# Performance work log

Measured on AMD Instinct MI355X. Metric: run time of the kernel, lower is better.

The kernel has to match this reference:

```python
"""Two layers of a conditioned hybrid decoder (parallel RG-LRU + chunked GLA branches merged by
learned sigmoid gates, then a SwiGLU FFN), for a prompt group and a sample group that share weights.

Inputs:
  x_prompt (BATCH, SEQ, D_MODEL), x_sample (DEC_BATCH, DEC_SEQ, D_MODEL)
  c_prompt (BATCH, D_MODEL), c_sample (DEC_BATCH, D_MODEL)   per-sequence conditioning vectors
  state_conv (DEPTH, DEC_BATCH, CONV_W-1, D_RNN)   last pre-conv rows of the RG-LRU branch
  state_lru  (DEPTH, DEC_BATCH, D_RNN)             RG-LRU hidden state
  state_gla  (DEPTH, DEC_BATCH, GLA_HEADS, GLA_DK, GLA_DV)  GLA matrix state
  weights stacked with a leading DEPTH axis, plus final_g (D_MODEL,)
Output tuple:
  (y_prompt (BATCH, SEQ, D_MODEL),
   y_sample (DEC_BATCH, DEC_SEQ, D_MODEL),
   new_conv_prompt (DEPTH, BATCH, CONV_W-1, D_RNN),
   new_lru_prompt  (DEPTH, BATCH, D_RNN),
   new_gla_prompt  (DEPTH, BATCH, GLA_HEADS, GLA_DK, GLA_DV),
   new_conv_sample (DEPTH, DEC_BATCH, CONV_W-1, D_RNN),
   new_lru_sample  (DEPTH, DEC_BATCH, D_RNN),
   new_gla_sample  (DEPTH, DEC_BATCH, GLA_HEADS, GLA_DK, GLA_DV))
"""
import jax, jax.numpy as jnp
from jax import lax
import numpy as np

D_MODEL = 1024
BATCH = 8
SEQ = 2048
DEPTH = 2
DEC_BATCH = 128
DEC_SEQ = 4

LRU_BW = 128
D_RNN = (4 * D_MODEL // 3) // LRU_BW * LRU_BW
LRU_BLOCKS = D_RNN // LRU_BW
CONV_W = 4
LRU_C = 8.0
GLA_HEADS = 4
GLA_DK_TOTAL = D_MODEL // 2
GLA_DV_TOTAL = D_MODEL
GLA_DK = GLA_DK_TOTAL // GLA_HEADS
GLA_DV = GLA_DV_TOTAL // GLA_HEADS
GLA_RANK = 16
GLA_TAU = 16.0
GLA_CHUNK = 16
D_FF = ((8 * D_MODEL // 3 + 255) // 256) * 256
EPS = 1e-6
IN_SIZES = (D_RNN, D_RNN, GLA_DK_TOTAL, GLA_DK_TOTAL, GLA_DV_TOTAL, GLA_DV_TOTAL, GLA_RANK, D_MODEL, D_MODEL)
N_IN = sum(IN_SIZES)


def _rmsnorm(x, g):
    xf = x.astype(jnp.float32)
    return xf * lax.rsqrt(jnp.mean(xf * xf, axis=-1, keepdims=True) + EPS) * g.astype(jnp.float32)


def _lin_combine(e1, e2):
    a1, b1 = e1
    a2, b2 = e2
    return a1 * a2, a2 * b1 + b2


def _causal_conv(u, buf, w, b):
    xa = jnp.concatenate([buf.astype(jnp.float32), u], axis=1)
    T = u.shape[1]
    out = b.astype(jnp.float32)
    for i in range(CONV_W):
        out = out + xa[:, i:i + T] * w[i].astype(jnp.float32)
    return out, xa[:, -(CONV_W - 1):]


def _rg_lru(xc, h0, wa, ba, wx, bx, lam):
    B, T, _ = xc.shape
    xb = xc.reshape(B, T, LRU_BLOCKS, LRU_BW)
    r = jax.nn.sigmoid(jnp.einsum('btnw,nwv->btnv', xb, wa.astype(jnp.float32)).reshape(B, T, D_RNN) + ba)
    i = jax.nn.sigmoid(jnp.einsum('btnw,nwv->btnv', xb, wx.astype(jnp.float32)).reshape(B, T, D_RNN) + bx)
    log_a = -LRU_C * jax.nn.softplus(-lam.astype(jnp.float32)) * r
    a = jnp.exp(log_a)
    b = jnp.sqrt(-jnp.expm1(2.0 * log_a)) * (i * xc)
    b = b.at[:, 0].add(a[:, 0] * h0.astype(jnp.float32))
    _, h = lax.associative_scan(_lin_combine, (a, b), axis=1)
    return h, h[:, -1]


def _gla_chunked(q, k, v, g, S0):
    B, T, H, K = q.shape
    V = v.shape[-1]
    C = min(GLA_CHUNK, T)
    n = -(-T // C)
    pad = n * C - T

    def blocks(z):
        z = jnp.pad(z, ((0, 0), (0, pad), (0, 0), (0, 0)))
        return z.reshape(B, n, C, H, z.shape[-1]).transpose(1, 0, 3, 2, 4)

    mask = jnp.tril(jnp.ones((C, C), dtype=bool))[:, :, None]

    def step(S, inp):
        qc, kc, vc, gc = inp
        bc = jnp.cumsum(gc, axis=2)
        decay = jnp.exp(jnp.where(mask, bc[:, :, :, None, :] - bc[:, :, None, :, :], -jnp.inf))
        att = jnp.einsum('bhik,bhjk,bhijk->bhij', qc, kc, decay)
        o = jnp.einsum('bhij,bhjv->bhiv', att, vc) + jnp.einsum('bhik,bhkv->bhiv', qc * jnp.exp(bc), S)
        b_last = bc[:, :, -1:, :]
        S = jnp.exp(b_last[:, :, 0, :])[..., None] * S + jnp.einsum('bhjk,bhjv->bhkv', kc * jnp.exp(b_last - bc), vc)
        return S, o

    S_T, o = lax.scan(step, S0.astype(jnp.float32), (blocks(q), blocks(k), blocks(v), blocks(g)))
    o = o.transpose(1, 0, 3, 2, 4).reshape(B, n * C, H, V)[:, :T]
    return o, S_T


def _layer(x, c, conv_buf, h0, S0, norm1_g, norm2_g, ada_w, ada_b, w_in, conv_w, conv_b,
           lru_wa, lru_ba, lru_wx, lru_bx, lru_lambda, gla_wa2, gla_ba, gla_norm_g,
           proj_a, proj_b, w_out, ffn_w1, ffn_w2):
    B, T, _ = x.shape
    mod = jax.nn.silu(c.astype(jnp.float32)) @ ada_w + ada_b
    sh1, sc1, gt1, sh2, sc2, gt2 = jnp.split(mod[:, None, :], 6, axis=-1)
    h = _rmsnorm(x, norm1_g) * (1.0 + sc1) + sh1
    u = h @ w_in
    idx = [int(s) for s in np.cumsum(IN_SIZES)[:-1]]
    u_x, u_g, u_q, u_k, u_v, u_r, u_lr, u_ga, u_gb = jnp.split(u, idx, axis=-1)
    xc, new_conv = _causal_conv(u_x, conv_buf, conv_w, conv_b)
    h_lru, h_T = _rg_lru(xc, h0, lru_wa, lru_ba, lru_wx, lru_bx, lru_lambda)
    y_a = h_lru * jax.nn.gelu(u_g)
    q = u_q.reshape(B, T, GLA_HEADS, GLA_DK) * (GLA_DK ** -0.5)
    k = u_k.reshape(B, T, GLA_HEADS, GLA_DK)
    v = u_v.reshape(B, T, GLA_HEADS, GLA_DV)
    g = (jax.nn.log_sigmoid(u_lr @ gla_wa2 + gla_ba) / GLA_TAU).reshape(B, T, GLA_HEADS, GLA_DK)
    o, S_T = _gla_chunked(q, k, v, g, S0)
    o = o * lax.rsqrt(jnp.mean(o * o, axis=-1, keepdims=True) + EPS) * gla_norm_g.reshape(GLA_HEADS, GLA_DV)
    y_b = o.reshape(B, T, GLA_DV_TOTAL) * jax.nn.silu(u_r)
    m = jax.nn.sigmoid(u_ga) * (y_a @ proj_a) + jax.nn.sigmoid(u_gb) * (y_b @ proj_b)
    x = (x + gt1 * (m @ w_out)).astype(x.dtype)
    h2 = _rmsnorm(x, norm2_g) * (1.0 + sc2) + sh2
    f1, f2 = jnp.split(h2 @ ffn_w1, 2, axis=-1)
    x = (x + gt2 * ((jax.nn.silu(f1) * f2) @ ffn_w2)).astype(x.dtype)
    return x, new_conv.astype(x.dtype), h_T.astype(x.dtype), S_T.astype(x.dtype)


def setup_inputs(seed: int = 0) -> dict:
    key = jax.random.key(seed)
    ks = jax.random.split(key, 32)
    nrm = jax.random.normal
    D = D_MODEL
    u = jax.random.uniform(ks[20], (DEPTH, D_RNN), minval=0.9, maxval=0.999)
    s = u ** (1.0 / LRU_C)
    lru_lambda = jnp.log(s) - jnp.log1p(-s)
    return {
        "x_prompt": nrm(ks[0], (BATCH, SEQ, D)),
        "x_sample": nrm(ks[1], (DEC_BATCH, DEC_SEQ, D)),
        "c_prompt": nrm(ks[2], (BATCH, D)),
        "c_sample": nrm(ks[3], (DEC_BATCH, D)),
        "state_conv": nrm(ks[4], (DEPTH, DEC_BATCH, CONV_W - 1, D_RNN)) * 0.5,
        "state_lru": nrm(ks[5], (DEPTH, DEC_BATCH, D_RNN)) * 0.5,
        "state_gla": nrm(ks[6], (DEPTH, DEC_BATCH, GLA_HEADS, GLA_DK, GLA_DV)) * 0.3,
        "norm1_g": 1.0 + 0.05 * nrm(ks[7], (DEPTH, D)),
        "norm2_g": 1.0 + 0.05 * nrm(ks[8], (DEPTH, D)),
        "ada_w": nrm(ks[9], (DEPTH, D, 6 * D)) * (0.3 * D ** -0.5),
        "ada_b": 0.05 * nrm(ks[10], (DEPTH, 6 * D)),
        "w_in": nrm(ks[11], (DEPTH, D, N_IN)) * D ** -0.5,
        "conv_w": nrm(ks[12], (DEPTH, CONV_W, D_RNN)) * CONV_W ** -0.5,
        "conv_b": 0.02 * nrm(ks[13], (DEPTH, D_RNN)),
        "lru_wa": nrm(ks[14], (DEPTH, LRU_BLOCKS, LRU_BW, LRU_BW)) * LRU_BW ** -0.5,
        "lru_ba": 0.02 * nrm(ks[15], (DEPTH, D_RNN)),
        "lru_wx": nrm(ks[16], (DEPTH, LRU_BLOCKS, LRU_BW, LRU_BW)) * LRU_BW ** -0.5,
        "lru_bx": 0.02 * nrm(ks[17], (DEPTH, D_RNN)),
        "lru_lambda": lru_lambda,
        "gla_wa2": nrm(ks[18], (DEPTH, GLA_RANK, GLA_DK_TOTAL)) * GLA_RANK ** -0.5,
        "gla_ba": 1.0 + 0.1 * nrm(ks[19], (DEPTH, GLA_DK_TOTAL)),
        "gla_norm_g": 1.0 + 0.05 * nrm(ks[21], (DEPTH, GLA_DV_TOTAL)),
        "proj_a": nrm(ks[22], (DEPTH, D_RNN, D)) * D_RNN ** -0.5,
        "proj_b": nrm(ks[23], (DEPTH, GLA_DV_TOTAL, D)) * GLA_DV_TOTAL ** -0.5,
        "w_out": nrm(ks[24], (DEPTH, D, D)) * D ** -0.5,
        "ffn_w1": nrm(ks[25], (DEPTH, D, 2 * D_FF)) * D ** -0.5,
        "ffn_w2": nrm(ks[26], (DEPTH, D_FF, D)) * D_FF ** -0.5,
        "final_g": 1.0 + 0.05 * nrm(ks[27], (D,)),
    }


def reference(x_prompt, x_sample, c_prompt, c_sample, state_conv, state_lru, state_gla,
              norm1_g, norm2_g, ada_w, ada_b, w_in, conv_w, conv_b, lru_wa, lru_ba, lru_wx, lru_bx,
              lru_lambda, gla_wa2, gla_ba, gla_norm_g, proj_a, proj_b, w_out, ffn_w1, ffn_w2, final_g):
    Bp = x_prompt.shape[0]
    dt = x_prompt.dtype
    xp, xs = x_prompt, x_sample
    conv_p, lru_p, gla_p, conv_s, lru_s, gla_s = [], [], [], [], [], []
    for l in range(DEPTH):
        p = (norm1_g[l], norm2_g[l], ada_w[l], ada_b[l], w_in[l], conv_w[l], conv_b[l],
             lru_wa[l], lru_ba[l], lru_wx[l], lru_bx[l], lru_lambda[l], gla_wa2[l], gla_ba[l],
             gla_norm_g[l], proj_a[l], proj_b[l], w_out[l], ffn_w1[l], ffn_w2[l])
        xp, cb, hT, ST = _layer(xp, c_prompt,
                                jnp.zeros((Bp, CONV_W - 1, D_RNN), dt),
                                jnp.zeros((Bp, D_RNN), dt),
                                jnp.zeros((Bp, GLA_HEADS, GLA_DK, GLA_DV), dt), *p)
        conv_p.append(cb); lru_p.append(hT); gla_p.append(ST)
        xs, cb, hT, ST = _layer(xs, c_sample, state_conv[l], state_lru[l], state_gla[l], *p)
        conv_s.append(cb); lru_s.append(hT); gla_s.append(ST)
    y_prompt = _rmsnorm(xp, final_g).astype(x_prompt.dtype)
    y_sample = _rmsnorm(xs, final_g).astype(x_sample.dtype)
    return (y_prompt, y_sample, jnp.stack(conv_p), jnp.stack(lru_p), jnp.stack(gla_p),
            jnp.stack(conv_s), jnp.stack(lru_s), jnp.stack(gla_s))
```

## Files before the change

### kernel.hip

```cpp
#include <hip/hip_runtime.h>
#include <hip/hip_cooperative_groups.h>
#include <cstdio>
#include <cstdint>
namespace cg = cooperative_groups;

constexpr int D = 1024, MP = 16384, MS = 512, M = MP + MS, NB = 136, SEQ = 2048;
constexpr int DR = 1280, DKT = 512, DVT = 1024, DFF = 2816, NINP = 7936, NMOD = 6144;
constexpr int X0 = 0, G0 = 1280, Q0 = 2560, K0 = 3072, V0 = 3584, R0 = 4608, GA0 = 5632, GB0 = 6656, LR0 = 7680;
constexpr float EPS = 1e-6f;

namespace pg8 {
#define PG8_LAS __attribute__((address_space(3)))
typedef unsigned short bf16_t;
typedef short bf16x8 __attribute__((ext_vector_type(8)));
typedef float f32x4 __attribute__((ext_vector_type(4)));
typedef unsigned u32x4 __attribute__((ext_vector_type(4)));
constexpr int BM = 256, BK = 64, HALF = 128, HTB = HALF * BK * 2  , STAGE_BYTES = 8 * HTB, NXCD = 8, WGM = 8;

__host__ __device__ __forceinline__ int lds_byte(int r, int c) { const int st = (r >> 4) * 2 + (c >> 5), rr = r & 15, cc = c & 31, ob = rr * 64 + cc * 2; return st * 1024 + (ob ^ (((ob >> 9) & 1) << 5)); }
__host__ __device__ __forceinline__ void stage_rc(int b, int& R, int& C) { const int st = b / 1024, sb = b % 1024, swz = sb ^ (((sb >> 9) & 1) << 5); R = (st >> 1) * 16 + swz / 64; C = (st & 1) * 32 + (swz % 64) / 2; }
__host__ __device__ __forceinline__ int perm32(int rho) { const int n = rho >> 4, i = rho & 15; return 8 * (i >> 2) + 4 * n + (i & 3); }

struct Unit { int pm, pn; };
struct Gemm { const bf16_t* A; const bf16_t* Bt; int M, N, K, lda, ldb; };
// ... 333 lines not shown
        else { const f32x4 a = *(const f32x4*)(sc + col), b = *(const f32x4*)(sh + col); o = o * (a + 1.0f) + b;
            u32x2 w; w.x = cvtpk(o.x, o.y); w.y = cvtpk(o.z, o.w); *(u32x2*)(orow + col) = w; } }
}

struct ScanP { int l; };
typedef const float* fptr_t;
__device__ __forceinline__ fptr_t inp(int i) {
    const __attribute__((address_space(4))) unsigned char* kp = (const __attribute__((address_space(4))) unsigned char*)__builtin_amdgcn_kernarg_segment_ptr();
    asm volatile("" : "+s"(kp));
    return *(const __attribute__((address_space(4))) fptr_t*)(kp + 8 * i);
}
#define WSP ((unsigned char*)inp(29))
#define OUTP ((float*)inp(28))
__device__ __forceinline__ bf16 f2bf1(float x) { return (bf16)(cvtpk(x, 0.f) & 0xffffu); }
#define MFMA16(a, b, c) __builtin_amdgcn_mfma_f32_16x16x32_bf16((a), (b), (c), 0, 0, 0)

template <bool SAMPLE>
__device__ __forceinline__ void lru_item(LAS unsigned char* lds, const ScanP& P, int item, int dry = 0) {
    int tid_ = threadIdx.x; asm volatile("" : "+v"(tid_));
    const int tid = tid_, lane = tid & 63, w = __builtin_amdgcn_readfirstlane(tid >> 6), fr = lane & 15, fq = lane >> 4;
    const int n = item % 10, bb = item / 10;
    const int row0 = SAMPLE ? MP + bb * 64 : bb * SEQ;
    const int nch = SAMPLE ? 1 : SEQ / 64;
    LAS bf16* XC = (LAS bf16*)lds;
    const int l = P.l; bf16* const U = (bf16*)(WSP + WS_U);
    const bf16* wg = (const bf16*)(WSP + WS_WG + l * SZ_WG) + (size_t)n * 256 * 128;
    bf16x8 Bw[2][4];
#pragma unroll
    for (int nt = 0; nt < 2; ++nt)
#pragma unroll
// ... 32 lines not shown
                    uv[0] = bflo(q.x); uv[1] = bfhi(q.x); uv[2] = bflo(q.y); uv[3] = bfhi(q.y); uv[4] = bflo(q.z); uv[5] = bfhi(q.z); uv[6] = bflo(q.w); uv[7] = bfhi(q.w); }
                else if (from_u) { const u32x4 q = *(const u32x4*)(U + (size_t)(r0 + tl - d) * NINP + X0 + cch);
                    uv[0] = bflo(q.x); uv[1] = bfhi(q.x); uv[2] = bflo(q.y); uv[3] = bfhi(q.y); uv[4] = bflo(q.z); uv[5] = bfhi(q.z); uv[6] = bflo(q.w); uv[7] = bfhi(q.w); }
                else if (zero) {
#pragma unroll
                    for (int j = 0; j < 8; ++j) uv[j] = 0.f; }
                else { const int b = bb * 16 + (tl >> 2); const float* sp = st_conv + ((size_t)b * 3 + (3 + (tl & 3) - d)) * DR + cch;
                    const f32x4 s0 = *(const f32x4*)sp, s1 = *(const f32x4*)(sp + 4);
                    uv[0] = s0.x; uv[1] = s0.y; uv[2] = s0.z; uv[3] = s0.w; uv[4] = s1.x; uv[5] = s1.y; uv[6] = s1.z; uv[7] = s1.w; }
#pragma unroll
                for (int j = 0; j < 8; ++j) xc[j] += cw[3 - d][j] * uv[j];
            }
            u32x4 o; o.x = cvtpk(xc[0], xc[1]); o.y = cvtpk(xc[2], xc[3]); o.z = cvtpk(xc[4], xc[5]); o.w = cvtpk(xc[6], xc[7]);
            *(LAS u32x4*)(XC + tl * 136 + 8 * cg) = o;
        }
        __syncthreads();
        if (!SAMPLE && c + 1 < nch) LRU_LOADC(c + 1);
        bf16 gv[4][4];
#pragma unroll
        for (int mt = 0; mt < 4; ++mt)
#pragma unroll
            for (int e = 0; e < 4; ++e) gv[mt][e] = U[(size_t)(r0 + 16 * mt + 4 * fq + e) * NINP + G0 + ch];
        f32x4 acc[4][2];
#pragma unroll
        for (int mt = 0; mt < 4; ++mt) { acc[mt][0] = (f32x4){0.f, 0.f, 0.f, 0.f}; acc[mt][1] = (f32x4){0.f, 0.f, 0.f, 0.f};
#pragma unroll
            for (int ks = 0; ks < 4; ++ks) { const bf16x8 a = *(const LAS bf16x8*)(XC + (16 * mt + fr) * 136 + 32 * ks + 8 * fq);
                acc[mt][0] = MFMA16(a, Bw[0][ks], acc[mt][0]); acc[mt][1] = MFMA16(a, Bw[1][ks], acc[mt][1]); } }
#pragma unroll
        for (int mt = 0; mt < 4; ++mt) {
            float Pe[4], Qe[4];
// ... 6 lines not shown
            float hin;
            if (!SAMPLE) {
                float Pi = Pe[3], Qi = Qe[3];
                { const float Pp = bperm(lane - 16, Pi), Qp = bperm(lane - 16, Qi); if (fq >= 1) { Qi = Pi * Qp + Qi; Pi = Pi * Pp; } }
                { const float Pp = bperm(lane - 32, Pi), Qp = bperm(lane - 32, Qi); if (fq >= 2) { Qi = Pi * Qp + Qi; Pi = Pi * Pp; } }
                float Px = bperm(lane - 16, Pi), Qx = bperm(lane - 16, Qi); if (fq == 0) { Px = 1.f; Qx = 0.f; }
                hin = Px * hc + Qx;
            } else { hin = st_lru[(size_t)(bb * 16 + 4 * mt + fq) * DR + ch]; }
            float hv[4];
#pragma unroll
            for (int e = 0; e < 4; ++e) hv[e] = Pe[e] * hin + Qe[e];
            if (!SAMPLE) hc = bperm(48 + fr, hv[3]); else if (!dry) o_lru_s[(size_t)(bb * 16 + 4 * mt + fq) * DR + ch] = hv[3];
#pragma unroll
            for (int e = 0; e < 4; ++e) if (!dry || hv[e] == 1.2345e30f) U[(size_t)(r0 + 16 * mt + 4 * fq + e) * NINP + G0 + ch] = f2bf1(hv[e] * bf2f(gv[mt][e]));
        }
        __syncthreads();
    }
#undef LRU_LOADC
    if (dry) return;
    if (!SAMPLE) {
        if (fq == 0) (OUTP + O_LRUP + (size_t)l * 8 * DR)[(size_t)bb * DR + ch] = hc;
        if (tid < 384) { const int j = tid >> 7, cc = tid & 127; (OUTP + O_CONVP + (size_t)l * 8 * 3 * DR)[((size_t)bb * 3 + j) * DR + n * 128 + cc] = bf2f(U[(size_t)(row0 + SEQ - 3 + j) * NINP + X0 + n * 128 + cc]); }
    } else {
        for (int idx = tid; idx < 6144; idx += NTHR) { const int s = idx / 384, rem = idx % 384, j = rem >> 7, cc = rem & 127;
            (OUTP + O_CONVS + (size_t)l * 128 * 3 * DR)[((size_t)(bb * 16 + s) * 3 + j) * DR + n * 128 + cc] = bf2f(U[(size_t)(row0 + 4 * s + 1 + j) * NINP + X0 + n * 128 + cc]); }
    }
}

__device__ __forceinline__ void lru_half_item(LAS unsigned char* lds, int l, int item) {
    int tid_ = threadIdx.x; asm volatile("" : "+v"(tid_));
    const int tid = tid_, lane = tid & 63, w = __builtin_amdgcn_readfirstlane(tid >> 6), fr = lane & 15, fq = lane >> 4, ct = w & 3, rh = w >> 2;
// ... 27 lines not shown
    for (int c = 0; c < nch; ++c) {
        const int r0 = row0 + c * 64;
#pragma unroll
        for (int p = 0; p < 2; ++p) {
            const int tl = tt + 32 * p; float xc[8];
#pragma unroll
            for (int j = 0; j < 8; ++j) xc[j] = cb[j];
#pragma unroll
            for (int d = 0; d < 4; ++d) { const u32x4 q = uq[p][d];
                const float uv[8] = {bflo(q.x), bfhi(q.x), bflo(q.y), bfhi(q.y), bflo(q.z), bfhi(q.z), bflo(q.w), bfhi(q.w)};
#pragma unroll
                for (int j = 0; j < 8; ++j) xc[j] += cw[3 - d][j] * uv[j]; }
            u32x4 o; o.x = cvtpk(xc[0], xc[1]); o.y = cvtpk(xc[2], xc[3]); o.z = cvtpk(xc[4], xc[5]); o.w = cvtpk(xc[6], xc[7]);
            *(LAS u32x4*)(XC + tl * 136 + 8 * cg) = o;
        }
        __syncthreads();
        if (c + 1 < nch) LRU_LOADC(c + 1);
        bf16 gv[2][4];
#pragma unroll
        for (int mi = 0; mi < 2; ++mi)
#pragma unroll
            for (int e = 0; e < 4; ++e) gv[mi][e] = U[(size_t)(r0 + 32 * rh + 16 * mi + 4 * fq + e) * NINP + G0 + ch];
        f32x4 acc[2][2];
#pragma unroll
        for (int mi = 0; mi < 2; ++mi) { acc[mi][0] = (f32x4){0.f, 0.f, 0.f, 0.f}; acc[mi][1] = (f32x4){0.f, 0.f, 0.f, 0.f};
#pragma unroll
            for (int ks = 0; ks < 4; ++ks) { const bf16x8 a = *(const LAS bf16x8*)(XC + (32 * rh + 16 * mi + fr) * 136 + 32 * ks + 8 * fq);
                acc[mi][0] = MFMA16(a, Bw[0][ks], acc[mi][0]); acc[mi][1] = MFMA16(a, Bw[1][ks], acc[mi][1]); } }
        float Pe[2][4], Qe[2][4], Px[2], Qx[2], PT[2], QT[2];
#pragma unroll
        for (int mi = 0; mi < 2; ++mi) {
#pragma unroll
            for (int e = 0; e < 4; ++e) { const int tl = 32 * rh + 16 * mi + 4 * fq + e;
                const float r = fsigmoid(acc[mi][0][e] + ba), ii = fsigmoid(acc[mi][1][e] + bx), la = cl * r, a = fexp(la), x2 = 2.0f * la;
                const float om = (x2 > -0.1f) ? -x2 * (1.0f + x2 * (0.5f + x2 * (0.16666667f + x2 * 0.041666668f))) : 1.0f - a * a;
                const float xcv = bf2f(XC[tl * 136 + chl]), bv = __builtin_amdgcn_sqrtf(om) * ii * xcv;
                if (e == 0) { Pe[mi][0] = a; Qe[mi][0] = bv; } else { Pe[mi][e] = a * Pe[mi][e - 1]; Qe[mi][e] = a * Qe[mi][e - 1] + bv; } }
            float Pi = Pe[mi][3], Qi = Qe[mi][3];
            { const float Pp = bperm(lane - 16, Pi), Qp = bperm(lane - 16, Qi); if (fq >= 1) { Qi = Pi * Qp + Qi; Pi = Pi * Pp; } }
            { const float Pp = bperm(lane - 32, Pi), Qp = bperm(lane - 32, Qi); if (fq >= 2) { Qi = Pi * Qp + Qi; Pi = Pi * Pp; } }
            float px = bperm(lane - 16, Pi), qx = bperm(lane - 16, Qi); if (fq == 0) { px = 1.f; qx = 0.f; }
            Px[mi] = px; Qx[mi] = qx;
            PT[mi] = bperm(48 + fr, Pi); QT[mi] = bperm(48 + fr, Qi);
        }
        const float P32 = PT[1] * PT[0], Q32 = PT[1] * QT[0] + QT[1];
        float hs = 0.f;
        if (rh == 0) { hs = HC[16 * ct + fr]; if (fq == 0) HX[16 * ct + fr] = P32 * hs + Q32; }
        __syncthreads();
        if (rh == 1) { hs = HX[16 * ct + fr]; hlast = P32 * hs + Q32; if (fq == 0) HC[16 * ct + fr] = hlast; }
        const float hs1 = PT[0] * hs + QT[0];
#pragma unroll
        for (int mi = 0; mi < 2; ++mi) { const float hin = Px[mi] * (mi == 0 ? hs : hs1) + Qx[mi];
#pragma unroll
            for (int e = 0; e < 4; ++e) U[(size_t)(r0 + 32 * rh + 16 * mi + 4 * fq + e) * NINP + G0 + ch] = f2bf1((Pe[mi][e] * hin + Qe[mi][e]) * bf2f(gv[mi][e])); }
    }
#undef LRU_LOADC
    if (rh == 1 && fq == 0) (OUTP + O_LRUP + (size_t)l * 8 * DR)[(size_t)bb * DR + ch] = hlast;
    if (tid < 192) { const int j = tid >> 6, cc = hf * 64 + (tid & 63); (OUTP + O_CONVP + (size_t)l * 8 * 3 * DR)[((size_t)bb * 3 + j) * DR + n * 128 + cc] = bf2f(U[(size_t)(row0 + SEQ - 3 + j) * NINP + X0 + n * 128 + cc]); }
    __syncthreads();
}

__device__ __forceinline__ void gla_prep(LAS unsigned char* lds, int l, int item, int dry = 0) {
    int tid_ = threadIdx.x; asm volatile("" : "+v"(tid_));
    const int tid = tid_;
    LAS float* LRS = (LAS float*)lds; LAS float* TOT = (LAS float*)(lds + 4096);
    const int cidx = item >> 2, h = item & 3;
    const int r0 = cidx < 256 ? (cidx >> 5) * SEQ + (cidx & 31) * 64 : MP + 4 * (cidx - 256), nv = cidx < 256 ? 64 : 4;
    const int c = tid & 127, tg = tid >> 7;
    bf16* const U = (bf16*)(WSP + WS_U);
    float wa2c[16];
#pragma unroll
    for (int r = 0; r < 16; ++r) wa2c[r] = (inp(19) + (size_t)l * 16 * DKT)[r * DKT + h * 128 + c];
    const float gba = (inp(20) + (size_t)l * DKT)[h * 128 + c];
    if (tid < 128) { const int t = tid >> 1, hf = tid & 1; u32x4 a = {0u, 0u, 0u, 0u};
        if (t < nv) a = *(const u32x4*)(U + (size_t)(r0 + t) * NINP + LR0 + 8 * hf);
        const f32x4 l0 = {bflo(a.x), bfhi(a.x), bflo(a.y), bfhi(a.y)}, l1 = {bflo(a.z), bfhi(a.z), bflo(a.w), bfhi(a.w)};
        *(LAS f32x4*)(LRS + t * 16 + 8 * hf) = l0; *(LAS f32x4*)(LRS + t * 16 + 8 * hf + 4) = l1; }
    float qv[16], kv[16];
#pragma unroll
    for (int i = 0; i < 16; ++i) { const int t = 16 * tg + i; qv[i] = 0.f; kv[i] = 0.f;
        if (t < nv) { const bf16* up = U + (size_t)(r0 + t) * NINP + h * 128 + c; qv[i] = bf2f(up[Q0]); kv[i] = bf2f(up[K0]); } }
    __syncthreads();
    float bc[16]; float run = 0.f;
#pragma unroll
    for (int i = 0; i < 16; ++i) { const int t = 16 * tg + i; float g = 0.f;
        if (t < nv) { const LAS f32x4* lp = (const LAS f32x4*)(LRS + t * 16); const f32x4 a = lp[0], b = lp[1], cc = lp[2], d = lp[3];
            float pre = gba;
            pre += wa2c[0] * a.x + wa2c[1] * a.y + wa2c[2] * a.z + wa2c[3] * a.w + wa2c[4] * b.x + wa2c[5] * b.y + wa2c[6] * b.z + wa2c[7] * b.w;
            pre += wa2c[8] * cc.x + wa2c[9] * cc.y + wa2c[10] * cc.z + wa2c[11] * cc.w + wa2c[12] * d.x + wa2c[13] * d.y + wa2c[14] * d.z + wa2c[15] * d.w;
            g = (fminf(pre, 0.f) - __logf(1.0f + fexp(-fabsf(pre)))) * 0.0625f; }
        run += g; bc[i] = run; }
    TOT[tg * 128 + c] = run;
    __syncthreads();
    float off = 0.f, blast = 0.f;
#pragma unroll
    for (int j = 0; j < 4; ++j) { const float v = TOT[j * 128 + c]; blast += v; if (j < tg) off += v; }
    float kdv[16];
#pragma unroll
    for (int i = 0; i < 16; ++i) { const int t = 16 * tg + i; const float bci = bc[i] + off;
        if (t < nv && !dry) { bf16* up = U + (size_t)(r0 + t) * NINP + h * 128 + c; up[Q0] = f2bf1(qv[i] * fexp(bci)); up[K0] = f2bf1(kv[i] * fexp(-bci)); }
        kdv[i] = kv[i] * fexp(blast - bci); }
    { u32x4 k0, k1; k0.x = cvtpk(kdv[0], kdv[1]); k0.y = cvtpk(kdv[2], kdv[3]); k0.z = cvtpk(kdv[4], kdv[5]); k0.w = cvtpk(kdv[6], kdv[7]);
      k1.x = cvtpk(kdv[8], kdv[9]); k1.y = cvtpk(kdv[10], kdv[11]); k1.z = cvtpk(kdv[12], kdv[13]); k1.w = cvtpk(kdv[14], kdv[15]);
      bf16* kd = (bf16*)(WSP + WS_KD) + (size_t)item * 8192 + c * 64 + 16 * tg; if (!dry || k0.x == 0x12345u) { *(u32x4*)kd = k0; *(u32x4*)(kd + 8) = k1; } }
    if (tg == 0 && !dry) ((float*)(WSP + WS_EL))[(size_t)item * 128 + c] = fexp(blast);
    __syncthreads();
}

__device__ __forceinline__ void gla_rec(LAS unsigned char* lds, int l, int h, int vh, int row_base, int nch, int nv_last, int cidx0, const float* S0, float* ST, int dry = 0) {
    int tid_ = threadIdx.x; asm volatile("" : "+v"(tid_));
    const int tid = tid_, lane = tid & 63, w = __builtin_amdgcn_readfirstlane(tid >> 6), fr = lane & 15, fq = lane >> 4;
    LAS bf16* Qs = (LAS bf16*)lds; LAS bf16* Ks = (LAS bf16*)(lds + 17408); LAS bf16* KDT = (LAS bf16*)(lds + 34816); LAS bf16* VT = (LAS bf16*)(lds + 53248);
    LAS bf16* ATT = (LAS bf16*)(lds + 71680); LAS float* EL = (LAS float*)(lds + 80896);
    bf16* const U = (bf16*)(WSP + WS_U); const bf16* const KDg = (const bf16*)(WSP + WS_KD); const float* const ELg = (const float*)(WSP + WS_EL);
    f32x4 S[8];
#pragma unroll
    for (int kt = 0; kt < 8; ++kt)
#pragma unroll
        for (int e = 0; e < 4; ++e) S[kt][e] = S0 ? S0[(size_t)(16 * kt + 4 * fq + e) * 256 + 16 * w + fr] : 0.f;
    u32x4 pq[2][2], pk[2][2], pd[2][2], pv[2][2]; f32x4 pe[2] = {{0.f, 0.f, 0.f, 0.f}, {0.f, 0.f, 0.f, 0.f}};
#define GLA_LOADC(ci_, u_) do { const int r0_ = row_base + (ci_) * 64, nv_ = ((ci_) == nch - 1) ? nv_last : 64; const size_t it_ = (size_t)(cidx0 + (ci_)) * 4 + h; \
        _Pragma("unroll") for (int p = 0; p < 2; ++p) { const int idx = tid + 512 * p, t = idx >> 4, seg = idx & 15, tv = idx & 63, sv = idx >> 6; \
            const u32x4 z4 = {0u, 0u, 0u, 0u}; pq[u_][p] = z4; pk[u_][p] = z4; pv[u_][p] = z4; \
            if (t < nv_) { const bf16* up = U + (size_t)(r0_ + t) * NINP + h * 128 + 8 * seg; pq[u_][p] = *(const u32x4*)(up + Q0); pk[u_][p] = *(const u32x4*)(up + K0); } \
            pd[u_][p] = *(const u32x4*)(KDg + it_ * 8192 + idx * 8); \
            if (tv < nv_) pv[u_][p] = *(const u32x4*)(U + (size_t)(r0_ + tv) * NINP + V0 + h * 256 + vh * 128 + 8 * sv); } \
        if (tid < 32) pe[u_] = *(const f32x4*)(ELg + it_ * 128 + 4 * tid); } while (0)
    GLA_LOADC(0, 0);
    if (nch > 1) GLA_LOADC(1, 1);
    for (int c2 = 0; c2 < nch; c2 += 2) {
#pragma unroll
      for (int u = 0; u < 2; ++u) { const int ci = c2 + u; if (ci < nch) {
        const int r0 = row_base + ci * 64, nv = (ci == nch - 1) ? nv_last : 64;
#pragma unroll
        for (int p = 0; p < 2; ++p) { const int idx = tid + 512 * p, t = idx >> 4, seg = idx & 15, tv = idx & 63, sv = idx >> 6;
            *(LAS u32x4*)(Qs + t * 136 + 8 * seg) = pq[u][p]; *(LAS u32x4*)(Ks + t * 136 + 8 * seg) = pk[u][p];
            *(LAS u32x4*)(KDT + (idx >> 3) * 72 + (idx & 7) * 8) = pd[u][p];
            LAS bf16* vp = VT + (8 * sv) * 72 + tv; const u32x4 vv = pv[u][p];
            vp[0] = (bf16)(vv.x & 0xffffu); vp[72] = (bf16)(vv.x >> 16); vp[144] = (bf16)(vv.y & 0xffffu); vp[216] = (bf16)(vv.y >> 16);
            vp[288] = (bf16)(vv.z & 0xffffu); vp[360] = (bf16)(vv.z >> 16); vp[432] = (bf16)(vv.w & 0xffffu); vp[504] = (bf16)(vv.w >> 16); }
        if (tid < 32) *(LAS f32x4*)(EL + 4 * tid) = pe[u];
        __syncthreads();
        if (ci + 2 < nch) GLA_LOADC(ci + 2, u);
        { const int it = w >> 1;
#pragma unroll
          for (int jj = 0; jj < 2; ++jj) { const int jt = (w & 1) * 2 + jj; f32x4 a4 = {0.f, 0.f, 0.f, 0.f};
#pragma unroll
            for (int ks = 0; ks < 4; ++ks) { const bf16x8 a = *(const LAS bf16x8*)(Ks + (16 * jt + fr) * 136 + 32 * ks + 8 * fq), b = *(const LAS bf16x8*)(Qs + (16 * it + fr) * 136 + 32 * ks + 8 * fq);
                a4 = MFMA16(a, b, a4); }
            const int i = 16 * it + fr;
#pragma unroll
            for (int e = 0; e < 4; ++e) if (16 * jt + 4 * fq + e > i) a4[e] = 0.f;
            u32x2 o2; o2.x = cvtpk(a4[0], a4[1]); o2.y = cvtpk(a4[2], a4[3]);
            *(LAS u32x2*)(ATT + i * 72 + 16 * jt + 4 * fq) = o2; } }
        __syncthreads();
        bf16x8 vb[2], Sp[4];
#pragma unroll
        for (int js = 0; js < 2; ++js) vb[js] = *(const LAS bf16x8*)(VT + (16 * w + fr) * 72 + 32 * js + 8 * fq);
#pragma unroll
        for (int ks = 0; ks < 4; ++ks) { u32x4 pk4; const f32x4 s0 = S[2 * ks], s1 = S[2 * ks + 1];
            pk4.x = cvtpk(s0[0], s0[1]); pk4.y = cvtpk(s0[2], s0[3]); pk4.z = cvtpk(s1[0], s1[1]); pk4.w = cvtpk(s1[2], s1[3]); Sp[ks] = __builtin_bit_cast(bf16x8, pk4); }
        f32x4 o[4];
#pragma unroll
        for (int it = 0; it < 4; ++it) { f32x4 oo = {0.f, 0.f, 0.f, 0.f};
#pragma unroll
            for (int js = 0; js < 2; ++js) if (2 * js <= it) { const bf16x8 aa = *(const LAS bf16x8*)(ATT + (16 * it + fr) * 72 + 32 * js + 8 * fq); oo = MFMA16(aa, vb[js], oo); }
#pragma unroll
            for (int ks = 0; ks < 4; ++ks) { const u32x2 lo = *(const LAS u32x2*)(Qs + (16 * it + fr) * 136 + 32 * ks + 4 * fq), hi = *(const LAS u32x2*)(Qs + (16 * it + fr) * 136 + 32 * ks + 16 + 4 * fq);
                u32x4 q4; q4.x = lo.x; q4.y = lo.y; q4.z = hi.x; q4.w = hi.y; oo = MFMA16(__builtin_bit_cast(bf16x8, q4), Sp[ks], oo); }
            o[it] = oo; }
#pragma unroll
        for (int kt = 0; kt < 8; ++kt) { const f32x4 el = *(const LAS f32x4*)(EL + 16 * kt + 4 * fq); S[kt] *= el; }
#pragma unroll
        for (int js = 0; js < 2; ++js)
#pragma unroll
            for (int kt = 0; kt < 8; ++kt) { const bf16x8 a = *(const LAS bf16x8*)(KDT + (16 * kt + fr) * 72 + 32 * js + 8 * fq); S[kt] = MFMA16(a, vb[js], S[kt]); }
#pragma unroll
        for (int it = 0; it < 4; ++it)
#pragma unroll
            for (int e = 0; e < 4; ++e) { const int row = 16 * it + 4 * fq + e;
                if (row < nv && (!dry || o[it][e] == 1.2345e30f)) U[(size_t)(r0 + row) * NINP + V0 + h * 256 + vh * 128 + 16 * w + fr] = f2bf1(o[it][e]); }
        __syncthreads();
      } }
    }
#undef GLA_LOADC
#pragma unroll
    for (int kt = 0; kt < 8; ++kt)
#pragma unroll
        for (int e = 0; e < 4; ++e) if (!dry || S[kt][e] == 1.2345e30f) ST[(size_t)(16 * kt + 4 * fq + e) * 256 + 16 * w + fr] = S[kt][e];
}
__device__ __forceinline__ void gla_fin_row(bf16* U, const float* gnorm, int row, int lane, int dry = 0) {
    const u32x4* op = (const u32x4*)(U + (size_t)row * NINP + V0 + 16 * lane); u32x4* rp = (u32x4*)(U + (size_t)row * NINP + R0 + 16 * lane);
    const u32x4 o0 = op[0], o1 = op[1], r0 = rp[0], r1 = rp[1];
    float ov[16] = {bflo(o0.x), bfhi(o0.x), bflo(o0.y), bfhi(o0.y), bflo(o0.z), bfhi(o0.z), bflo(o0.w), bfhi(o0.w), bflo(o1.x), bfhi(o1.x), bflo(o1.y), bfhi(o1.y), bflo(o1.z), bfhi(o1.z), bflo(o1.w), bfhi(o1.w)};
    const float rv[16] = {bflo(r0.x), bfhi(r0.x), bflo(r0.y), bfhi(r0.y), bflo(r0.z), bfhi(r0.z), bflo(r0.w), bfhi(r0.w), bflo(r1.x), bfhi(r1.x), bflo(r1.y), bfhi(r1.y), bflo(r1.z), bfhi(r1.z), bflo(r1.w), bfhi(r1.w)};
    float ss = 0.f;
#pragma unroll
// ... 14 lines not shown
    int tid_ = threadIdx.x; asm volatile("" : "+v"(tid_));
    const int tid = tid_, lane = tid & 63, w = __builtin_amdgcn_readfirstlane(tid >> 6), fr = lane & 15, fq = lane >> 4, wr = w & 3, wc = w >> 2;
    const int r = tid >> 3, seg = tid & 7, ns = K >> 7;
    const bf16* ap = A + (size_t)r * lda + 8 * seg; const bf16* bp = Bt + (size_t)r * ldb + 8 * seg;
    u32x4 pa[3][2], pb[3][2];
#pragma unroll
    for (int u = 0; u < 3; ++u) if (u < ns) {
#pragma unroll
        for (int hh = 0; hh < 2; ++hh) { pa[u][hh] = *(const u32x4*)(ap + u * 128 + 64 * hh); pb[u][hh] = *(const u32x4*)(bp + u * 128 + 64 * hh); } }
    for (int s0 = 0; s0 < ns; s0 += 3) {
#pragma unroll
        for (int u = 0; u < 3; ++u) { const int st = s0 + u; if (st < ns) {
            LAS bf16* As = (LAS bf16*)(lds + u * 34816); LAS bf16* Bs = (LAS bf16*)(lds + u * 34816 + 17408);
#pragma unroll
            for (int hh = 0; hh < 2; ++hh) { *(LAS u32x4*)(As + r * 136 + 64 * hh + 8 * seg) = pa[u][hh]; *(LAS u32x4*)(Bs + r * 136 + 64 * hh + 8 * seg) = pb[u][hh]; }
            __syncthreads();
            if (st + 3 < ns) {
#pragma unroll
                for (int hh = 0; hh < 2; ++hh) { pa[u][hh] = *(const u32x4*)(ap + (st + 3) * 128 + 64 * hh); pb[u][hh] = *(const u32x4*)(bp + (st + 3) * 128 + 64 * hh); } }
#pragma unroll
            for (int kk = 0; kk < 4; ++kk) { const bf16x8 a = *(const LAS bf16x8*)(As + (16 * wr + fr) * 136 + 32 * kk + 8 * fq);
#pragma unroll
                for (int n = 0; n < 2; ++n) { const bf16x8 b = *(const LAS bf16x8*)(Bs + (32 * wc + 16 * n + fr) * 136 + 32 * kk + 8 * fq); acc[n] = MFMA16(a, b, acc[n]); } }
        } }
    }
    __syncthreads();
}

#define XB_TMO      128
#define XB_XCNT(j)  (256  + 64 * (j))
#define XB_XSUB(j)  (1280 + 64 * (j))
#define XB_XGEN(j)  (2304 + 64 * (j))
#define XB_TOP      3328
#define XB_TOPGEN   3392
#define XCD_BAR_WORDS 3456
#define XB_SPIN_CAP (1u << 18)

__device__ __forceinline__ unsigned xb_ld(unsigned* p)              { return __hip_atomic_load(p, __ATOMIC_RELAXED, __HIP_MEMORY_SCOPE_AGENT); }
__device__ __forceinline__ unsigned xb_add(unsigned* p, unsigned v) { return __hip_atomic_fetch_add(p, v, __ATOMIC_RELAXED, __HIP_MEMORY_SCOPE_AGENT); }
__device__ __forceinline__ unsigned xb_xcc_id() { return (unsigned)__builtin_amdgcn_s_getreg((3 << 11) | 20) & 0xFu; }
#define XB_SPIN(cond, bar) do { unsigned _sp = 0; while (cond) { __builtin_amdgcn_s_sleep(1); \
// ... 315 lines not shown
```

Before: 2.252 ms.

## Batch LDS fragment loads before MFMAs and use lightweight LDS barriers in scan kernels

Replaces __syncthreads with a custom barrier that waits only on LDS counters, so outstanding global prefetches are not drained at each barrier. In the LRU scan, GLA recurrence and small GEMM, all LDS fragments are loaded up front and sched_barrier separates them from the MFMA chains, which raises MFMA issue density and interleaves the scan shuffles across tiles. The GLA prefetch depth drops from two chunks to one, using a single register slot. This costs extra VGPRs and could lower occupancy, and the barrier is only correct if nothing depends on global-memory visibility across it.

```diff
diff --git a/kernel.hip b/kernel.hip
--- a/kernel.hip
+++ b/kernel.hip
@@ -371,6 +371,7 @@
 #define OUTP ((float*)inp(28))
 __device__ __forceinline__ bf16 f2bf1(float x) { return (bf16)(cvtpk(x, 0.f) & 0xffffu); }
 #define MFMA16(a, b, c) __builtin_amdgcn_mfma_f32_16x16x32_bf16((a), (b), (c), 0, 0, 0)
+#define LDS_BARRIER() do { asm volatile("s_waitcnt lgkmcnt(0)" ::: "memory"); __builtin_amdgcn_s_barrier(); asm volatile("" ::: "memory"); } while (0)
 
 template <bool SAMPLE>
 __device__ __forceinline__ void lru_item(LAS unsigned char* lds, const ScanP& P, int item, int dry = 0) {
@@ -433,7 +434,7 @@
             u32x4 o; o.x = cvtpk(xc[0], xc[1]); o.y = cvtpk(xc[2], xc[3]); o.z = cvtpk(xc[4], xc[5]); o.w = cvtpk(xc[6], xc[7]);
             *(LAS u32x4*)(XC + tl * 136 + 8 * cg) = o;
         }
-        __syncthreads();
+        LDS_BARRIER();
         if (!SAMPLE && c + 1 < nch) LRU_LOADC(c + 1);
         bf16 gv[4][4];
 #pragma unroll
@@ -470,7 +471,7 @@
 #pragma unroll
             for (int e = 0; e < 4; ++e) if (!dry || hv[e] == 1.2345e30f) U[(size_t)(r0 + 16 * mt + 4 * fq + e) * NINP + G0 + ch] = f2bf1(hv[e] * bf2f(gv[mt][e]));
         }
-        __syncthreads();
+        LDS_BARRIER();
     }
 #undef LRU_LOADC
     if (dry) return;
@@ -528,39 +529,57 @@
             u32x4 o; o.x = cvtpk(xc[0], xc[1]); o.y = cvtpk(xc[2], xc[3]); o.z = cvtpk(xc[4], xc[5]); o.w = cvtpk(xc[6], xc[7]);
             *(LAS u32x4*)(XC + tl * 136 + 8 * cg) = o;
         }
-        __syncthreads();
+        LDS_BARRIER();
         if (c + 1 < nch) LRU_LOADC(c + 1);
         bf16 gv[2][4];
 #pragma unroll
         for (int mi = 0; mi < 2; ++mi)
 #pragma unroll
             for (int e = 0; e < 4; ++e) gv[mi][e] = U[(size_t)(r0 + 32 * rh + 16 * mi + 4 * fq + e) * NINP + G0 + ch];
+        bf16x8 af[2][4]; float xcv[2][4];
+#pragma unroll
+        for (int mi = 0; mi < 2; ++mi)
+#pragma unroll
+            for (int ks = 0; ks < 4; ++ks) af[mi][ks] = *(const LAS bf16x8*)(XC + (32 * rh + 16 * mi + fr) * 136 + 32 * ks + 8 * fq);
+#pragma unroll
+        for (int mi = 0; mi < 2; ++mi)
+#pragma unroll
+            for (int e = 0; e < 4; ++e) xcv[mi][e] = bf2f(XC[(32 * rh + 16 * mi + 4 * fq + e) * 136 + chl]);
+        __builtin_amdgcn_sched_barrier(0);
         f32x4 acc[2][2];
 #pragma unroll
-        for (int mi = 0; mi < 2; ++mi) { acc[mi][0] = (f32x4){0.f, 0.f, 0.f, 0.f}; acc[mi][1] = (f32x4){0.f, 0.f, 0.f, 0.f};
-#pragma unroll
-            for (int ks = 0; ks < 4; ++ks) { const bf16x8 a = *(const LAS bf16x8*)(XC + (32 * rh + 16 * mi + fr) * 136 + 32 * ks + 8 * fq);
-                acc[mi][0] = MFMA16(a, Bw[0][ks], acc[mi][0]); acc[mi][1] = MFMA16(a, Bw[1][ks], acc[mi][1]); } }
-        float Pe[2][4], Qe[2][4], Px[2], Qx[2], PT[2], QT[2];
+        for (int mi = 0; mi < 2; ++mi) { acc[mi][0] = (f32x4){0.f, 0.f, 0.f, 0.f}; acc[mi][1] = (f32x4){0.f, 0.f, 0.f, 0.f}; }
+#pragma unroll
+        for (int ks = 0; ks < 4; ++ks)
+#pragma unroll
+            for (int mi = 0; mi < 2; ++mi) { acc[mi][0] = MFMA16(af[mi][ks], Bw[0][ks], acc[mi][0]); acc[mi][1] = MFMA16(af[mi][ks], Bw[1][ks], acc[mi][1]); }
+        float Pe[2][4], Qe[2][4], Px[2], Qx[2], PT[2], QT[2], Pi[2], Qi[2];
 #pragma unroll
         for (int mi = 0; mi < 2; ++mi) {
 #pragma unroll
-            for (int e = 0; e < 4; ++e) { const int tl = 32 * rh + 16 * mi + 4 * fq + e;
+            for (int e = 0; e < 4; ++e) {
                 const float r = fsigmoid(acc[mi][0][e] + ba), ii = fsigmoid(acc[mi][1][e] + bx), la = cl * r, a = fexp(la), x2 = 2.0f * la;
                 const float om = (x2 > -0.1f) ? -x2 * (1.0f + x2 * (0.5f + x2 * (0.16666667f + x2 * 0.041666668f))) : 1.0f - a * a;
-                const float xcv = bf2f(XC[tl * 136 + chl]), bv = __builtin_amdgcn_sqrtf(om) * ii * xcv;
+                const float bv = __builtin_amdgcn_sqrtf(om) * ii * xcv[mi][e];
                 if (e == 0) { Pe[mi][0] = a; Qe[mi][0] = bv; } else { Pe[mi][e] = a * Pe[mi][e - 1]; Qe[mi][e] = a * Qe[mi][e - 1] + bv; } }
-            float Pi = Pe[mi][3], Qi = Qe[mi][3];
-            { const float Pp = bperm(lane - 16, Pi), Qp = bperm(lane - 16, Qi); if (fq >= 1) { Qi = Pi * Qp + Qi; Pi = Pi * Pp; } }
-            { const float Pp = bperm(lane - 32, Pi), Qp = bperm(lane - 32, Qi); if (fq >= 2) { Qi = Pi * Qp + Qi; Pi = Pi * Pp; } }
-            float px = bperm(lane - 16, Pi), qx = bperm(lane - 16, Qi); if (fq == 0) { px = 1.f; qx = 0.f; }
-            Px[mi] = px; Qx[mi] = qx;
-            PT[mi] = bperm(48 + fr, Pi); QT[mi] = bperm(48 + fr, Qi);
-        }
+            Pi[mi] = Pe[mi][3]; Qi[mi] = Qe[mi][3]; }
+        { float Pp[2], Qp[2];
+#pragma unroll
+          for (int mi = 0; mi < 2; ++mi) { Pp[mi] = bperm(lane - 16, Pi[mi]); Qp[mi] = bperm(lane - 16, Qi[mi]); }
+#pragma unroll
+          for (int mi = 0; mi < 2; ++mi) if (fq >= 1) { Qi[mi] = Pi[mi] * Qp[mi] + Qi[mi]; Pi[mi] = Pi[mi] * Pp[mi]; }
+#pragma unroll
+          for (int mi = 0; mi < 2; ++mi) { Pp[mi] = bperm(lane - 32, Pi[mi]); Qp[mi] = bperm(lane - 32, Qi[mi]); }
+#pragma unroll
+          for (int mi = 0; mi < 2; ++mi) if (fq >= 2) { Qi[mi] = Pi[mi] * Qp[mi] + Qi[mi]; Pi[mi] = Pi[mi] * Pp[mi]; }
+#pragma unroll
+          for (int mi = 0; mi < 2; ++mi) { Px[mi] = bperm(lane - 16, Pi[mi]); Qx[mi] = bperm(lane - 16, Qi[mi]); PT[mi] = bperm(48 + fr, Pi[mi]); QT[mi] = bperm(48 + fr, Qi[mi]); }
+#pragma unroll
+          for (int mi = 0; mi < 2; ++mi) if (fq == 0) { Px[mi] = 1.f; Qx[mi] = 0.f; } }
         const float P32 = PT[1] * PT[0], Q32 = PT[1] * QT[0] + QT[1];
         float hs = 0.f;
         if (rh == 0) { hs = HC[16 * ct + fr]; if (fq == 0) HX[16 * ct + fr] = P32 * hs + Q32; }
-        __syncthreads();
+        LDS_BARRIER();
         if (rh == 1) { hs = HX[16 * ct + fr]; hlast = P32 * hs + Q32; if (fq == 0) HC[16 * ct + fr] = hlast; }
         const float hs1 = PT[0] * hs + QT[0];
 #pragma unroll
@@ -571,7 +590,7 @@
 #undef LRU_LOADC
     if (rh == 1 && fq == 0) (OUTP + O_LRUP + (size_t)l * 8 * DR)[(size_t)bb * DR + ch] = hlast;
     if (tid < 192) { const int j = tid >> 6, cc = hf * 64 + (tid & 63); (OUTP + O_CONVP + (size_t)l * 8 * 3 * DR)[((size_t)bb * 3 + j) * DR + n * 128 + cc] = bf2f(U[(size_t)(row0 + SEQ - 3 + j) * NINP + X0 + n * 128 + cc]); }
-    __syncthreads();
+    LDS_BARRIER();
 }
 
 __device__ __forceinline__ void gla_prep(LAS unsigned char* lds, int l, int item, int dry = 0) {
@@ -594,7 +613,7 @@
 #pragma unroll
     for (int i = 0; i < 16; ++i) { const int t = 16 * tg + i; qv[i] = 0.f; kv[i] = 0.f;
         if (t < nv) { const bf16* up = U + (size_t)(r0 + t) * NINP + h * 128 + c; qv[i] = bf2f(up[Q0]); kv[i] = bf2f(up[K0]); } }
-    __syncthreads();
+    LDS_BARRIER();
     float bc[16]; float run = 0.f;
 #pragma unroll
     for (int i = 0; i < 16; ++i) { const int t = 16 * tg + i; float g = 0.f;
@@ -605,7 +624,7 @@
             g = (fminf(pre, 0.f) - __logf(1.0f + fexp(-fabsf(pre)))) * 0.0625f; }
         run += g; bc[i] = run; }
     TOT[tg * 128 + c] = run;
-    __syncthreads();
+    LDS_BARRIER();
     float off = 0.f, blast = 0.f;
 #pragma unroll
     for (int j = 0; j < 4; ++j) { const float v = TOT[j * 128 + c]; blast += v; if (j < tg) off += v; }
@@ -618,7 +637,7 @@
       k1.x = cvtpk(kdv[8], kdv[9]); k1.y = cvtpk(kdv[10], kdv[11]); k1.z = cvtpk(kdv[12], kdv[13]); k1.w = cvtpk(kdv[14], kdv[15]);
       bf16* kd = (bf16*)(WSP + WS_KD) + (size_t)item * 8192 + c * 64 + 16 * tg; if (!dry || k0.x == 0x12345u) { *(u32x4*)kd = k0; *(u32x4*)(kd + 8) = k1; } }
     if (tg == 0 && !dry) ((float*)(WSP + WS_EL))[(size_t)item * 128 + c] = fexp(blast);
-    __syncthreads();
+    LDS_BARRIER();
 }
 
 __device__ __forceinline__ void gla_rec(LAS unsigned char* lds, int l, int h, int vh, int row_base, int nch, int nv_last, int cidx0, const float* S0, float* ST, int dry = 0) {
@@ -641,60 +660,94 @@
             if (tv < nv_) pv[u_][p] = *(const u32x4*)(U + (size_t)(r0_ + tv) * NINP + V0 + h * 256 + vh * 128 + 8 * sv); } \
         if (tid < 32) pe[u_] = *(const f32x4*)(ELg + it_ * 128 + 4 * tid); } while (0)
     GLA_LOADC(0, 0);
-    if (nch > 1) GLA_LOADC(1, 1);
     for (int c2 = 0; c2 < nch; c2 += 2) {
 #pragma unroll
       for (int u = 0; u < 2; ++u) { const int ci = c2 + u; if (ci < nch) {
         const int r0 = row_base + ci * 64, nv = (ci == nch - 1) ? nv_last : 64;
 #pragma unroll
         for (int p = 0; p < 2; ++p) { const int idx = tid + 512 * p, t = idx >> 4, seg = idx & 15, tv = idx & 63, sv = idx >> 6;
-            *(LAS u32x4*)(Qs + t * 136 + 8 * seg) = pq[u][p]; *(LAS u32x4*)(Ks + t * 136 + 8 * seg) = pk[u][p];
-            *(LAS u32x4*)(KDT + (idx >> 3) * 72 + (idx & 7) * 8) = pd[u][p];
-            LAS bf16* vp = VT + (8 * sv) * 72 + tv; const u32x4 vv = pv[u][p];
+            *(LAS u32x4*)(Qs + t * 136 + 8 * seg) = pq[0][p]; *(LAS u32x4*)(Ks + t * 136 + 8 * seg) = pk[0][p];
+            *(LAS u32x4*)(KDT + (idx >> 3) * 72 + (idx & 7) * 8) = pd[0][p];
+            LAS bf16* vp = VT + (8 * sv) * 72 + tv; const u32x4 vv = pv[0][p];
             vp[0] = (bf16)(vv.x & 0xffffu); vp[72] = (bf16)(vv.x >> 16); vp[144] = (bf16)(vv.y & 0xffffu); vp[216] = (bf16)(vv.y >> 16);
             vp[288] = (bf16)(vv.z & 0xffffu); vp[360] = (bf16)(vv.z >> 16); vp[432] = (bf16)(vv.w & 0xffffu); vp[504] = (bf16)(vv.w >> 16); }
-        if (tid < 32) *(LAS f32x4*)(EL + 4 * tid) = pe[u];
-        __syncthreads();
-        if (ci + 2 < nch) GLA_LOADC(ci + 2, u);
-        { const int it = w >> 1;
-#pragma unroll
-          for (int jj = 0; jj < 2; ++jj) { const int jt = (w & 1) * 2 + jj; f32x4 a4 = {0.f, 0.f, 0.f, 0.f};
-#pragma unroll
-            for (int ks = 0; ks < 4; ++ks) { const bf16x8 a = *(const LAS bf16x8*)(Ks + (16 * jt + fr) * 136 + 32 * ks + 8 * fq), b = *(const LAS bf16x8*)(Qs + (16 * it + fr) * 136 + 32 * ks + 8 * fq);
-                a4 = MFMA16(a, b, a4); }
-            const int i = 16 * it + fr;
-#pragma unroll
-            for (int e = 0; e < 4; ++e) if (16 * jt + 4 * fq + e > i) a4[e] = 0.f;
-            u32x2 o2; o2.x = cvtpk(a4[0], a4[1]); o2.y = cvtpk(a4[2], a4[3]);
+        if (tid < 32) *(LAS f32x4*)(EL + 4 * tid) = pe[0];
+        LDS_BARRIER();
+        if (ci + 1 < nch) GLA_LOADC(ci + 1, 0);
+#define SB() __builtin_amdgcn_sched_barrier(0)
+        { const int it = w >> 1; bf16x8 qf[4], kf[2][4];
+#pragma unroll
+          for (int ks = 0; ks < 4; ++ks) { qf[ks] = *(const LAS bf16x8*)(Qs + (16 * it + fr) * 136 + 32 * ks + 8 * fq);
+#pragma unroll
+            for (int jj = 0; jj < 2; ++jj) kf[jj][ks] = *(const LAS bf16x8*)(Ks + (16 * ((w & 1) * 2 + jj) + fr) * 136 + 32 * ks + 8 * fq); }
+          SB();
+          f32x4 a4[2] = {{0.f, 0.f, 0.f, 0.f}, {0.f, 0.f, 0.f, 0.f}};
+#pragma unroll
+          for (int ks = 0; ks < 4; ++ks) { a4[0] = MFMA16(kf[0][ks], qf[ks], a4[0]); a4[1] = MFMA16(kf[1][ks], qf[ks], a4[1]); }
+          const int i = 16 * it + fr;
+#pragma unroll
+          for (int jj = 0; jj < 2; ++jj) { const int jt = (w & 1) * 2 + jj;
+#pragma unroll
+            for (int e = 0; e < 4; ++e) if (16 * jt + 4 * fq + e > i) a4[jj][e] = 0.f;
+            u32x2 o2; o2.x = cvtpk(a4[jj][0], a4[jj][1]); o2.y = cvtpk(a4[jj][2], a4[jj][3]);
             *(LAS u32x2*)(ATT + i * 72 + 16 * jt + 4 * fq) = o2; } }
-        __syncthreads();
-        bf16x8 vb[2], Sp[4];
+        LDS_BARRIER();
+        bf16x8 vb[2], Sp[4], aaA[2], qaA[2][4], aaB[2][2], qaB[2][4];
+#define GLA_QA(dst_, it_, ks_) do { const u32x2 lo_ = *(const LAS u32x2*)(Qs + (16 * (it_) + fr) * 136 + 32 * (ks_) + 4 * fq), hi_ = *(const LAS u32x2*)(Qs + (16 * (it_) + fr) * 136 + 32 * (ks_) + 16 + 4 * fq); \
+            u32x4 q4_; q4_.x = lo_.x; q4_.y = lo_.y; q4_.z = hi_.x; q4_.w = hi_.y; dst_ = __builtin_bit_cast(bf16x8, q4_); } while (0)
 #pragma unroll
         for (int js = 0; js < 2; ++js) vb[js] = *(const LAS bf16x8*)(VT + (16 * w + fr) * 72 + 32 * js + 8 * fq);
+#pragma unroll
+        for (int ii = 0; ii < 2; ++ii) { aaA[ii] = *(const LAS bf16x8*)(ATT + (16 * ii + fr) * 72 + 8 * fq);
+#pragma unroll
+            for (int ks = 0; ks < 4; ++ks) GLA_QA(qaA[ii][ks], ii, ks); }
 #pragma unroll
         for (int ks = 0; ks < 4; ++ks) { u32x4 pk4; const f32x4 s0 = S[2 * ks], s1 = S[2 * ks + 1];
             pk4.x = cvtpk(s0[0], s0[1]); pk4.y = cvtpk(s0[2], s0[3]); pk4.z = cvtpk(s1[0], s1[1]); pk4.w = cvtpk(s1[2], s1[3]); Sp[ks] = __builtin_bit_cast(bf16x8, pk4); }
+        SB();
+#pragma unroll
+        for (int ii = 0; ii < 2; ++ii) {
+#pragma unroll
+            for (int js = 0; js < 2; ++js) aaB[ii][js] = *(const LAS bf16x8*)(ATT + (16 * (2 + ii) + fr) * 72 + 32 * js + 8 * fq);
+#pragma unroll
+            for (int ks = 0; ks < 4; ++ks) GLA_QA(qaB[ii][ks], 2 + ii, ks); }
         f32x4 o[4];
-#pragma unroll
-        for (int it = 0; it < 4; ++it) { f32x4 oo = {0.f, 0.f, 0.f, 0.f};
-#pragma unroll
-            for (int js = 0; js < 2; ++js) if (2 * js <= it) { const bf16x8 aa = *(const LAS bf16x8*)(ATT + (16 * it + fr) * 72 + 32 * js + 8 * fq); oo = MFMA16(aa, vb[js], oo); }
-#pragma unroll
-            for (int ks = 0; ks < 4; ++ks) { const u32x2 lo = *(const LAS u32x2*)(Qs + (16 * it + fr) * 136 + 32 * ks + 4 * fq), hi = *(const LAS u32x2*)(Qs + (16 * it + fr) * 136 + 32 * ks + 16 + 4 * fq);
-                u32x4 q4; q4.x = lo.x; q4.y = lo.y; q4.z = hi.x; q4.w = hi.y; oo = MFMA16(__builtin_bit_cast(bf16x8, q4), Sp[ks], oo); }
-            o[it] = oo; }
-#pragma unroll
-        for (int kt = 0; kt < 8; ++kt) { const f32x4 el = *(const LAS f32x4*)(EL + 16 * kt + 4 * fq); S[kt] *= el; }
-#pragma unroll
-        for (int js = 0; js < 2; ++js)
-#pragma unroll
-            for (int kt = 0; kt < 8; ++kt) { const bf16x8 a = *(const LAS bf16x8*)(KDT + (16 * kt + fr) * 72 + 32 * js + 8 * fq); S[kt] = MFMA16(a, vb[js], S[kt]); }
+        { f32x4 o0 = {0.f, 0.f, 0.f, 0.f}, o1 = {0.f, 0.f, 0.f, 0.f};
+          o0 = MFMA16(aaA[0], vb[0], o0); o1 = MFMA16(aaA[1], vb[0], o1);
+#pragma unroll
+          for (int ks = 0; ks < 4; ++ks) { o0 = MFMA16(qaA[0][ks], Sp[ks], o0); o1 = MFMA16(qaA[1][ks], Sp[ks], o1); }
+          o[0] = o0; o[1] = o1; }
+        SB();
+        f32x4 elv[8];
+#pragma unroll
+        for (int kt = 0; kt < 8; ++kt) elv[kt] = *(const LAS f32x4*)(EL + 16 * kt + 4 * fq);
+        { f32x4 o2 = {0.f, 0.f, 0.f, 0.f}, o3 = {0.f, 0.f, 0.f, 0.f};
+#pragma unroll
+          for (int js = 0; js < 2; ++js) { o2 = MFMA16(aaB[0][js], vb[js], o2); o3 = MFMA16(aaB[1][js], vb[js], o3); }
+#pragma unroll
+          for (int ks = 0; ks < 4; ++ks) { o2 = MFMA16(qaB[0][ks], Sp[ks], o2); o3 = MFMA16(qaB[1][ks], Sp[ks], o3); }
+          o[2] = o2; o[3] = o3; }
+        SB();
+        bf16x8 kd0[8], kd1[8];
+#pragma unroll
+        for (int kt = 0; kt < 8; ++kt) kd0[kt] = *(const LAS bf16x8*)(KDT + (16 * kt + fr) * 72 + 8 * fq);
+#pragma unroll
+        for (int kt = 0; kt < 8; ++kt) kd1[kt] = *(const LAS bf16x8*)(KDT + (16 * kt + fr) * 72 + 32 + 8 * fq);
+#pragma unroll
+        for (int kt = 0; kt < 8; ++kt) S[kt] *= elv[kt];
+        SB();
+#pragma unroll
+        for (int kt = 0; kt < 8; ++kt) S[kt] = MFMA16(kd0[kt], vb[0], S[kt]);
+#pragma unroll
+        for (int kt = 0; kt < 8; ++kt) S[kt] = MFMA16(kd1[kt], vb[1], S[kt]);
+        SB();
+#undef GLA_QA
 #pragma unroll
         for (int it = 0; it < 4; ++it)
 #pragma unroll
             for (int e = 0; e < 4; ++e) { const int row = 16 * it + 4 * fq + e;
                 if (row < nv && (!dry || o[it][e] == 1.2345e30f)) U[(size_t)(r0 + row) * NINP + V0 + h * 256 + vh * 128 + 16 * w + fr] = f2bf1(o[it][e]); }
-        __syncthreads();
+        LDS_BARRIER();
       } }
     }
 #undef GLA_LOADC
@@ -739,17 +792,23 @@
             LAS bf16* As = (LAS bf16*)(lds + u * 34816); LAS bf16* Bs = (LAS bf16*)(lds + u * 34816 + 17408);
 #pragma unroll
             for (int hh = 0; hh < 2; ++hh) { *(LAS u32x4*)(As + r * 136 + 64 * hh + 8 * seg) = pa[u][hh]; *(LAS u32x4*)(Bs + r * 136 + 64 * hh + 8 * seg) = pb[u][hh]; }
-            __syncthreads();
+            LDS_BARRIER();
             if (st + 3 < ns) {
 #pragma unroll
                 for (int hh = 0; hh < 2; ++hh) { pa[u][hh] = *(const u32x4*)(ap + (st + 3) * 128 + 64 * hh); pb[u][hh] = *(const u32x4*)(bp + (st + 3) * 128 + 64 * hh); } }
-#pragma unroll
-            for (int kk = 0; kk < 4; ++kk) { const bf16x8 a = *(const LAS bf16x8*)(As + (16 * wr + fr) * 136 + 32 * kk + 8 * fq);
-#pragma unroll
-                for (int n = 0; n < 2; ++n) { const bf16x8 b = *(const LAS bf16x8*)(Bs + (32 * wc + 16 * n + fr) * 136 + 32 * kk + 8 * fq); acc[n] = MFMA16(a, b, acc[n]); } }
+            bf16x8 af[4], bf_[2][4];
+#pragma unroll
+            for (int kk = 0; kk < 4; ++kk) { af[kk] = *(const LAS bf16x8*)(As + (16 * wr + fr) * 136 + 32 * kk + 8 * fq);
+#pragma unroll
+                for (int n = 0; n < 2; ++n) bf_[n][kk] = *(const LAS bf16x8*)(Bs + (32 * wc + 16 * n + fr) * 136 + 32 * kk + 8 * fq); }
+            __builtin_amdgcn_sched_barrier(0);
+#pragma unroll
+            for (int kk = 0; kk < 4; ++kk)
+#pragma unroll
+                for (int n = 0; n < 2; ++n) acc[n] = MFMA16(af[kk], bf_[n][kk], acc[n]);
         } }
     }
-    __syncthreads();
+    LDS_BARRIER();
 }
 
 #define XB_TMO      128
```

New measurement: 2.204 ms. 1.02x faster.
